# Performance work log

Hardware: AMD Instinct MI355X
Metric: run time of the kernel (lower is better)

Reference implementation:

```python
"""Two-layer hybrid decoder trunk with parallel gated token mixers.

Each layer:
  sub-layer 1 (token mixing, Griffin-style gated parallel merge):
    h = RMSNorm(x) * (1 + scale1(c)) + shift1(c)
    z = h @ W_in, one combined projection whose columns are partitioned into
        [pool-mixer input | MLA q-latent | MLA kv-latent | MLA shared rope key |
         gate logits branch A | gate logits branch B]
    A = causal multi-scale pooling mixer (windows 2/4/8/16, one per channel group)
    B = multi-head latent attention (low-rank q and kv, decoupled rotary key)
    m = sigmoid(gA) * (A @ P_A) + sigmoid(gB) * (B @ P_B)
    x = x + gate1(c) * (m @ W_out)
  sub-layer 2 (channel mixing):
    h = RMSNorm(x) * (1 + scale2(c)) + shift2(c)
    x = x + gate2(c) * (relu(h @ W1)^2 @ W2)
Final RMSNorm.

Inputs: x (BATCH, SEQ, D_MODEL) f32, c (BATCH, D_MODEL) f32,
        positions (BATCH, SEQ) int32, per-layer weights stacked on a leading DEPTH axis.
Output: (BATCH, SEQ, D_MODEL).
"""
import math
import jax, jax.numpy as jnp
from jax import lax
import numpy as np

D_MODEL = 1024
BATCH = 4
SEQ = 4096
DEPTH = 2

POOL_WINDOWS = (2, 4, 8, 16)
N_POOL_GROUPS = len(POOL_WINDOWS)
POOL_GROUP_DIM = D_MODEL // 8
POOL_DIM = N_POOL_GROUPS * POOL_GROUP_DIM

N_HEADS = D_MODEL // 128
QK_NOPE = 64
QK_ROPE = 32
V_DIM = 64
Q_LORA = 384
KV_LORA = 256
ROPE_THETA = 10000.0
ATTN_DIM = N_HEADS * V_DIM
Q_BLOCK = 128

D_FF = 4 * D_MODEL

N_MOD = 6
EPS = 1e-6

IN_SPLITS = (POOL_DIM, Q_LORA, KV_LORA, QK_ROPE, D_MODEL, D_MODEL)
D_IN = sum(IN_SPLITS)


def rms_norm(x, g):
    xf = x.astype(jnp.float32)
    y = xf * lax.rsqrt(jnp.mean(xf * xf, axis=-1, keepdims=True) + EPS)
    return y.astype(x.dtype) * g


def apply_rope(x, cos, sin):
    half = x.shape[-1] // 2
    x1, x2 = x[..., :half], x[..., half:]
    return jnp.concatenate([x1 * cos - x2 * sin, x2 * cos + x1 * sin], axis=-1)


def pool_mixer(u, w_pool, pool_scale):
    B, S, _ = u.shape
    t = jnp.arange(S)
    outs = []
    for g, w in enumerate(POOL_WINDOWS):
        ug = u[..., g * POOL_GROUP_DIM:(g + 1) * POOL_GROUP_DIM].astype(jnp.float32)
        cs = jnp.cumsum(ug, axis=1)
        lag = jnp.pad(cs, ((0, 0), (w, 0), (0, 0)))[:, :S]
        cnt = jnp.minimum(t + 1, w).astype(jnp.float32)[None, :, None]
        outs.append(((cs - lag) / cnt - ug).astype(u.dtype))
    p = jnp.stack(outs, axis=2)
    y = jnp.einsum('bsgc,gcd->bsgd', p, w_pool).reshape(B, S, POOL_DIM)
    return y * pool_scale


def mla(c_q_raw, c_kv_raw, k_rope_raw, q_norm_g, w_uq, kv_norm_g, w_uk, w_uv, cos, sin):
    B, S, _ = c_q_raw.shape
    c_q = rms_norm(c_q_raw, q_norm_g)
    q = jnp.einsum('bsr,rhd->bshd', c_q, w_uq)
    q_nope = q[..., :QK_NOPE]
    q_rope = apply_rope(q[..., QK_NOPE:], cos[:, :, None, :], sin[:, :, None, :])
    c_kv = rms_norm(c_kv_raw, kv_norm_g)
    k_nope = jnp.einsum('bsr,rhd->bhsd', c_kv, w_uk)
    v = jnp.einsum('bsr,rhd->bhsd', c_kv, w_uv)
    k_rope = apply_rope(k_rope_raw, cos, sin)

    nb = S // Q_BLOCK
    def to_blocks(a):
        d = a.shape[-1]
        return a.reshape(B, nb, Q_BLOCK, N_HEADS, d).transpose(1, 0, 3, 2, 4)
    qn_b = to_blocks(q_nope)
    qr_b = to_blocks(q_rope)
    starts = jnp.arange(nb, dtype=jnp.int32) * Q_BLOCK
    key_pos = jnp.arange(S, dtype=jnp.int32)
    scale = 1.0 / math.sqrt(QK_NOPE + QK_ROPE)
    neg = jnp.finfo(jnp.float32).min

    def attend(args):
        qn, qr, start = args
        s = (jnp.einsum('bhqd,bhkd->bhqk', qn, k_nope)
             + jnp.einsum('bhqd,bkd->bhqk', qr, k_rope)).astype(jnp.float32) * scale
        q_pos = start + jnp.arange(Q_BLOCK, dtype=jnp.int32)
        mask = q_pos[:, None] >= key_pos[None, :]
        p = jax.nn.softmax(jnp.where(mask, s, neg), axis=-1)
        return jnp.einsum('bhqk,bhkd->bhqd', p.astype(v.dtype), v)

    o = lax.map(attend, (qn_b, qr_b, starts))
    return o.transpose(1, 0, 3, 2, 4).reshape(B, S, ATTN_DIM)


def setup_inputs(seed: int = 0) -> dict:
    key = jax.random.key(seed)
    ks = jax.random.split(key, 24)
    f32 = jnp.float32

    def dense(k, shape, fan_in, mult=1.0):
        return jax.random.normal(k, shape, f32) * (mult * fan_in ** -0.5)

    def gain(k, shape):
        return 1.0 + 0.02 * jax.random.normal(k, shape, f32)

    x = jax.random.normal(ks[0], (BATCH, SEQ, D_MODEL), f32)
    c = jax.random.normal(ks[1], (BATCH, D_MODEL), f32)
    offsets = jax.random.randint(ks[2], (BATCH, 1), 0, 1024, dtype=jnp.int32)
    positions = offsets + jnp.arange(SEQ, dtype=jnp.int32)[None, :]
    return {
        "x": x,
        "c": c,
        "positions": positions,
        "ln1_g": gain(ks[3], (DEPTH, D_MODEL)),
        "ln2_g": gain(ks[4], (DEPTH, D_MODEL)),
        "w_ada": dense(ks[5], (DEPTH, D_MODEL, N_MOD * D_MODEL), D_MODEL, 0.5),
        "b_ada": 0.01 * jax.random.normal(ks[6], (DEPTH, N_MOD * D_MODEL), f32),
        "w_in": dense(ks[7], (DEPTH, D_MODEL, D_IN), D_MODEL),
        "q_norm_g": gain(ks[8], (DEPTH, Q_LORA)),
        "w_uq": dense(ks[9], (DEPTH, Q_LORA, N_HEADS, QK_NOPE + QK_ROPE), Q_LORA),
        "kv_norm_g": gain(ks[10], (DEPTH, KV_LORA)),
        "w_uk": dense(ks[11], (DEPTH, KV_LORA, N_HEADS, QK_NOPE), KV_LORA),
        "w_uv": dense(ks[12], (DEPTH, KV_LORA, N_HEADS, V_DIM), KV_LORA),
        "w_pool": dense(ks[13], (DEPTH, N_POOL_GROUPS, POOL_GROUP_DIM, POOL_GROUP_DIM), POOL_GROUP_DIM),
        "pool_scale": gain(ks[14], (DEPTH, POOL_DIM)),
        "p_pool": dense(ks[15], (DEPTH, POOL_DIM, D_MODEL), POOL_DIM),
        "p_attn": dense(ks[16], (DEPTH, ATTN_DIM, D_MODEL), ATTN_DIM),
        "w_out": dense(ks[17], (DEPTH, D_MODEL, D_MODEL), D_MODEL),
        "w_ff1": dense(ks[18], (DEPTH, D_MODEL, D_FF), D_MODEL),
        "w_ff2": dense(ks[19], (DEPTH, D_FF, D_MODEL), D_FF),
        "final_g": gain(ks[20], (D_MODEL,)),
    }


def reference(x, c, positions, ln1_g, ln2_g, w_ada, b_ada, w_in, q_norm_g, w_uq,
              kv_norm_g, w_uk, w_uv, w_pool, pool_scale, p_pool, p_attn, w_out,
              w_ff1, w_ff2, final_g):
    inv_freq = ROPE_THETA ** (-jnp.arange(0, QK_ROPE, 2, dtype=jnp.float32) / QK_ROPE)
    ang = positions.astype(jnp.float32)[..., None] * inv_freq
    cos = jnp.cos(ang).astype(x.dtype)
    sin = jnp.sin(ang).astype(x.dtype)
    c_act = jax.nn.silu(c)
    cuts = np.cumsum(IN_SPLITS)[:-1].tolist()

    for l in range(DEPTH):
        mod = c_act @ w_ada[l] + b_ada[l]
        sh1, sc1, g1, sh2, sc2, g2 = [m[:, None, :] for m in jnp.split(mod, N_MOD, axis=-1)]

        h = rms_norm(x, ln1_g[l]) * (1.0 + sc1) + sh1
        z = h @ w_in[l]
        u_pool, c_q_raw, c_kv_raw, k_rope_raw, gz_a, gz_b = jnp.split(z, cuts, axis=-1)
        y_a = pool_mixer(u_pool, w_pool[l], pool_scale[l]) @ p_pool[l]
        y_b = mla(c_q_raw, c_kv_raw, k_rope_raw, q_norm_g[l], w_uq[l], kv_norm_g[l],
                  w_uk[l], w_uv[l], cos, sin) @ p_attn[l]
        merged = jax.nn.sigmoid(gz_a) * y_a + jax.nn.sigmoid(gz_b) * y_b
        x = x + g1 * (merged @ w_out[l])

        h2 = rms_norm(x, ln2_g[l]) * (1.0 + sc2) + sh2
        x = x + g2 * (jnp.square(jax.nn.relu(h2 @ w_ff1[l])) @ w_ff2[l])

    return rms_norm(x, final_g)
```

## Files before the change

kernel.hip:

```cpp
#include <hip/hip_runtime.h>
#include <hip/hip_cooperative_groups.h>
#include <cstdio>
#include <cstdint>
namespace cg = cooperative_groups;

#ifndef NAIVE_GEMM
#define NAIVE_GEMM 0
#endif
#ifndef NAIVE_ATTN
#define NAIVE_ATTN 0
#endif
#ifndef PHASE_MASK
#define PHASE_MASK 0xFFFFFFu
#endif
#define PEN(k) ((PHASE_MASK >> (k)) & 1u)
#ifndef CG_SYNC
#define CG_SYNC 0
#endif
#ifndef PROBE_MASK
#define PROBE_MASK 0u
#endif
#ifndef MULTI_LAUNCH
#define MULTI_LAUNCH 0
#endif
// ... 313 lines not shown
    bf16_t* F;
    __device__ __forceinline__ void operator()(const acc_t& acc, int brow, int bcol, int wr, int wc, int fr, int fq) const {
        EPI_ROWS { const size_t row = EPI_ROW;
#pragma unroll
            for (int bj = 0; bj < 2; ++bj) { const int col = bcol + bj * 128 + wc * 32 + 8 * fq; f32x4 v0 = acc[ai][bj][m][0], v1 = acc[ai][bj][m][1];
#pragma unroll
                for (int j = 0; j < 4; ++j) { const float r0 = fmaxf(v0[j], 0.f), r1 = fmaxf(v1[j], 0.f); v0[j] = r0 * r0; v1[j] = r1 * r1; }
                u32x4 w; w.x = pk2(v0[0], v0[1]); w.y = pk2(v0[2], v0[3]); w.z = pk2(v1[0], v1[1]); w.w = pk2(v1[2], v1[3]);
                *(u32x4*)(F + row * DFF + col) = w; } }
    }
};
struct EpiPoolP {
    bf16_t* AB; const float* scale;
    __device__ __forceinline__ void operator()(const acc_t& acc, int brow, int bcol, int wr, int wc, int fr, int fq) const {
        f32x4 sc0[2], sc1[2];
#pragma unroll
        for (int bj = 0; bj < 2; ++bj) { const int col = bcol + bj * 128 + wc * 32 + 8 * fq; sc0[bj] = *(const f32x4*)(scale + col); sc1[bj] = *(const f32x4*)(scale + col + 4); }
        EPI_ROWS { const size_t row = EPI_ROW;
#pragma unroll
            for (int bj = 0; bj < 2; ++bj) { const int col = bcol + bj * 128 + wc * 32 + 8 * fq; const f32x4 v0 = acc[ai][bj][m][0] * sc0[bj], v1 = acc[ai][bj][m][1] * sc1[bj];
                u32x4 w; w.x = pk2(v0[0], v0[1]); w.y = pk2(v0[2], v0[3]); w.z = pk2(v1[0], v1[1]); w.w = pk2(v1[2], v1[3]); *(u32x4*)(AB + row * 1024 + col) = w; } }
    }
};
struct EpiKP {
    bf16_t* Kk; const float* rstd;
    __device__ __forceinline__ void operator()(const acc_t& acc, int brow, int bcol, int wr, int wc, int fr, int fq) const {
        EPI_ROWS { const size_t row = EPI_ROW; const float rs = rstd[row];
#pragma unroll
            for (int bj = 0; bj < 2; ++bj) { const int col = bcol + bj * 128 + wc * 32 + 8 * fq; const f32x4 v0 = acc[ai][bj][m][0] * rs, v1 = acc[ai][bj][m][1] * rs;
                u32x4 w; w.x = pk2(v0[0], v0[1]); w.y = pk2(v0[2], v0[3]); w.z = pk2(v1[0], v1[1]); w.w = pk2(v1[2], v1[3]);
                *(u32x4*)(Kk + row * 768 + (col >> 6) * 96 + (col & 63)) = w; } }
    }
};
struct EpiPool {
    bf16_t* AB; const float* scale;
    __device__ __forceinline__ void operator()(const acc_t& acc, int brow, int bcol, int wr, int wc, int fr, int fq) const {
        EPI_ROWS { const size_t row = EPI_ROW;
            EPI_COLS { const int col = EPI_COL; const f32x4 v = acc[ai][bj][m][n] * *(const f32x4*)(scale + col); u32x2 w; w.x = pk2(v[0], v[1]); w.y = pk2(v[2], v[3]);
                *(u32x2*)(AB + row * 1024 + col) = w; } }
    }
};
struct EpiQ {
    bf16_t* Q; const float *rstd, *cs, *sn;
    __device__ __forceinline__ void operator()(const acc_t& acc, int brow, int bcol, int wr, int wc, int fr, int fq) const {
        EPI_ROWS { const size_t row = EPI_ROW; const float rs = rstd[row] * QSCALE;
            const f32x4 c4 = *(const f32x4*)(cs + row * 16 + fq * 4), s4 = *(const f32x4*)(sn + row * 16 + fq * 4);
#pragma unroll
            for (int bj = 0; bj < 2; ++bj) { const int col0 = bcol + bj * 128 + wc * 32; f32x4 v0 = acc[ai][bj][m][0] * rs, v1 = acc[ai][bj][m][1] * rs;
                if (((col0 >> 5) % 3) == 2) { const f32x4 r0 = v0 * c4 - v1 * s4, r1 = v1 * c4 + v0 * s4; v0 = r0; v1 = r1; }
                u32x2 w; w.x = pk2(v0[0], v0[1]); w.y = pk2(v0[2], v0[3]); *(u32x2*)(Q + row * 768 + col0 + fq * 4) = w;
                w.x = pk2(v1[0], v1[1]); w.y = pk2(v1[2], v1[3]); *(u32x2*)(Q + row * 768 + col0 + 16 + fq * 4) = w; } }
    }
};
struct EpiKV {
    bf16_t *Kk, *Vt; const float* rstd;
    __device__ __forceinline__ void operator()(const acc_t& acc, int brow, int bcol, int wr, int wc, int fr, int fq) const {
        EPI_ROWS { const size_t row = EPI_ROW; const float rs = rstd[row];
            EPI_COLS { const int col = EPI_COL; const f32x4 v = acc[ai][bj][m][n] * rs;
                if (col < 512) { u32x2 w; w.x = pk2(v[0], v[1]); w.y = pk2(v[2], v[3]); *(u32x2*)(Kk + row * 768 + (col >> 6) * 96 + (col & 63)) = w; }
                else { const size_t bb = row >> 12, s0_ = row & 4095, s = (s0_ & ~(size_t)12) | ((s0_ & 4) << 1) | ((s0_ & 8) >> 1); bf16_t* vp = Vt + (bb * 512 + (col - 512)) * 4096 + s;
                    vp[0] = (bf16_t)f2bf(v[0]); vp[4096] = (bf16_t)f2bf(v[1]); vp[8192] = (bf16_t)f2bf(v[2]); vp[12288] = (bf16_t)f2bf(v[3]); } } }
    }
};
struct EpiMerge1 {
    float* TMP; const bf16_t* GA;
    __device__ __forceinline__ void operator()(const acc_t& acc, int brow, int bcol, int wr, int wc, int fr, int fq) const {
        EPI_ROWS { const size_t row = EPI_ROW;
            EPI_COLS { const int col = EPI_COL; const u32x2 g = *(const u32x2*)(GA + row * 1024 + col); const f32x4 v = acc[ai][bj][m][n];
                f32x4 o; o[0] = sigmoidf(bflo(g.x)) * v[0]; o[1] = sigmoidf(bfhi(g.x)) * v[1]; o[2] = sigmoidf(bflo(g.y)) * v[2]; o[3] = sigmoidf(bfhi(g.y)) * v[3];
                *(f32x4*)(TMP + row * 1024 + col) = o; } }
    }
};
struct EpiMerge2 {
    const float* TMP; const bf16_t* GB; bf16_t* MRG;
    __device__ __forceinline__ void operator()(const acc_t& acc, int brow, int bcol, int wr, int wc, int fr, int fq) const {
        EPI_ROWS { const size_t row = EPI_ROW;
            EPI_COLS { const int col = EPI_COL; const u32x2 g = *(const u32x2*)(GB + row * 1024 + col); const f32x4 v = acc[ai][bj][m][n]; const f32x4 t = *(const f32x4*)(TMP + row * 1024 + col);
                f32x4 o; o[0] = t[0] + sigmoidf(bflo(g.x)) * v[0]; o[1] = t[1] + sigmoidf(bfhi(g.x)) * v[1]; o[2] = t[2] + sigmoidf(bflo(g.y)) * v[2]; o[3] = t[3] + sigmoidf(bfhi(g.y)) * v[3];
                u32x2 w; w.x = pk2(o[0], o[1]); w.y = pk2(o[2], o[3]); *(u32x2*)(MRG + row * 1024 + col) = w; } }
    }
};
struct EpiMergeDual {
    const bf16_t *GA, *GB; bf16_t* MRG;
    static __device__ __forceinline__ float em(float g) { return __expf(-fminf(fmaxf(g, -30.f), 30.f)); }
    __device__ __forceinline__ void mid(acc_t& acc, int brow, int bcol, int wr, int wc, int fr, int fq) const {
        asm volatile("" : "+v"(fr), "+v"(fq));
        EPI_ROWS { const size_t row = EPI_ROW;
            EPI_COLS { const int col = EPI_COL; const u32x2 ga = *(const u32x2*)(GA + row * 1024 + col), gb = *(const u32x2*)(GB + row * 1024 + col);
                f32x4 r; r[0] = (1.f + em(bflo(gb.x))) * __builtin_amdgcn_rcpf(1.f + em(bflo(ga.x))); r[1] = (1.f + em(bfhi(gb.x))) * __builtin_amdgcn_rcpf(1.f + em(bfhi(ga.x)));
                r[2] = (1.f + em(bflo(gb.y))) * __builtin_amdgcn_rcpf(1.f + em(bflo(ga.y))); r[3] = (1.f + em(bfhi(gb.y))) * __builtin_amdgcn_rcpf(1.f + em(bfhi(ga.y)));
                acc[ai][bj][m][n] *= r; }
            asm volatile("" ::: "memory"); }
    }
    __device__ __forceinline__ void operator()(const acc_t& acc, int brow, int bcol, int wr, int wc, int fr, int fq) const {
        EPI_ROWS { const size_t row = EPI_ROW;
            EPI_COLS { const int col = EPI_COL; const u32x2 gb = *(const u32x2*)(GB + row * 1024 + col); const f32x4 v = acc[ai][bj][m][n];
                f32x4 o; o[0] = v[0] * __builtin_amdgcn_rcpf(1.f + em(bflo(gb.x))); o[1] = v[1] * __builtin_amdgcn_rcpf(1.f + em(bfhi(gb.x)));
                o[2] = v[2] * __builtin_amdgcn_rcpf(1.f + em(bflo(gb.y))); o[3] = v[3] * __builtin_amdgcn_rcpf(1.f + em(bfhi(gb.y)));
                u32x2 w; w.x = pk2(o[0], o[1]); w.y = pk2(o[2], o[3]); *(u32x2*)(MRG + row * 1024 + col) = w; } }
    }
};
struct EpiMergeDualP {
    const bf16_t *GA, *GB; bf16_t* MRG;
    static __device__ __forceinline__ float em(float g) { return __expf(-fminf(fmaxf(g, -30.f), 30.f)); }
    static __device__ __forceinline__ float ratio(float gb, float ga) { return (1.f + em(gb)) * __builtin_amdgcn_rcpf(1.f + em(ga)); }
    __device__ __forceinline__ void mid(acc_t& acc, int brow, int bcol, int wr, int wc, int fr, int fq) const {
        asm volatile("" : "+v"(fr), "+v"(fq));
#pragma unroll
        for (int ai = 0; ai < 2; ++ai) {
            u32x4 ga[4][2], gb[4][2];
#pragma unroll
            for (int m = 0; m < 4; ++m) { const size_t row = EPI_ROW;
#pragma unroll
                for (int bj = 0; bj < 2; ++bj) { const int col = bcol + bj * 128 + wc * 32 + 8 * fq; ga[m][bj] = __builtin_nontemporal_load((const u32x4*)(GA + row * 1024 + col)); gb[m][bj] = *(const u32x4*)(GB + row * 1024 + col); } }
#pragma unroll
            for (int m = 0; m < 4; ++m)
#pragma unroll
                for (int bj = 0; bj < 2; ++bj) { const u32x4 a = ga[m][bj], b = gb[m][bj];
                    f32x4 r0, r1; r0[0] = ratio(bflo(b.x), bflo(a.x)); r0[1] = ratio(bfhi(b.x), bfhi(a.x)); r0[2] = ratio(bflo(b.y), bflo(a.y)); r0[3] = ratio(bfhi(b.y), bfhi(a.y));
                    r1[0] = ratio(bflo(b.z), bflo(a.z)); r1[1] = ratio(bfhi(b.z), bfhi(a.z)); r1[2] = ratio(bflo(b.w), bflo(a.w)); r1[3] = ratio(bfhi(b.w), bfhi(a.w));
                    acc[ai][bj][m][0] *= r0; acc[ai][bj][m][1] *= r1; }
            asm volatile("" ::: "memory");
        }
    }
    static __device__ __forceinline__ float sg(float g) { return __builtin_amdgcn_rcpf(1.f + em(g)); }
    __device__ __forceinline__ void operator()(const acc_t& acc, int brow, int bcol, int wr, int wc, int fr, int fq) const {
        EPI_ROWS { const size_t row = EPI_ROW;
#pragma unroll
            for (int bj = 0; bj < 2; ++bj) { const int col = bcol + bj * 128 + wc * 32 + 8 * fq; const u32x4 b = __builtin_nontemporal_load((const u32x4*)(GB + row * 1024 + col)); const f32x4 v0 = acc[ai][bj][m][0], v1 = acc[ai][bj][m][1];
                u32x4 w; w.x = pk2(v0[0] * sg(bflo(b.x)), v0[1] * sg(bfhi(b.x))); w.y = pk2(v0[2] * sg(bflo(b.y)), v0[3] * sg(bfhi(b.y)));
                w.z = pk2(v1[0] * sg(bflo(b.z)), v1[1] * sg(bfhi(b.z))); w.w = pk2(v1[2] * sg(bflo(b.w)), v1[3] * sg(bfhi(b.w)));
                *(u32x4*)(MRG + row * 1024 + col) = w; } }
    }
};
struct EpiRes {
    const float* xin; float* xout; const float* gate;
    __device__ __forceinline__ void operator()(const acc_t& acc, int brow, int bcol, int wr, int wc, int fr, int fq) const {
        const float* gb = gate + (size_t)(brow >> 12) * NMOD;
        EPI_ROWS { const size_t row = EPI_ROW;
            EPI_COLS { const int col = EPI_COL; const f32x4 g = *(const f32x4*)(gb + col); const f32x4 xi = __builtin_nontemporal_load((const f32x4*)(xin + row * 1024 + col));
                *(f32x4*)(xout + row * 1024 + col) = xi + g * acc[ai][bj][m][n]; } }
    }
};
template <int MODE, bool PL = false> struct EpiResNorm {
    const float* xin; float* xout; const float* gate; const float* ng; const float* nshift; const float* nscale; bf16_t* H; float* slots; unsigned* cnt; unsigned char* lds; int widx;
    __device__ __forceinline__ void operator()(acc_t& acc, int brow, int bcol, int wr, int wc, int fr, int fq) const {
        const int b = brow >> 12, pm = brow >> 8, pn = bcol >> 8;
        const float* gb = gate + (size_t)b * NMOD;
        float* P = (float*)lds; float* S = (float*)(lds + 4096);
        const int lane = fq * 16 + fr;
        EPI_ROWS { const size_t row = EPI_ROW; float sq = 0.f;
            EPI_COLS { const int col = PL ? (bcol + bj * 128 + wc * 32 + fq * 8 + n * 4) : EPI_COL; const f32x4 g = *(const f32x4*)(gb + col); const f32x4 xi = *(const f32x4*)(xin + row * 1024 + col);
                const f32x4 v = xi + g * acc[ai][bj][m][n]; acc[ai][bj][m][n] = v; sq += (v[0] * v[0] + v[1] * v[1]) + (v[2] * v[2] + v[3] * v[3]); }
            sq += __shfl_xor(sq, 16); sq += __shfl_xor(sq, 32);
            if (fq == 0) P[(ai * 128 + wr * 64 + m * 16 + fr) * 4 + wc] = sq; }
        __syncthreads();
        if (widx < 4) {
            const int r = widx * 64 + lane; const f32x4 pp = *(const f32x4*)(P + r * 4);
            __hip_atomic_store(slots + ((size_t)(brow + r) * 4 + pn), (pp[0] + pp[1]) + (pp[2] + pp[3]), __ATOMIC_RELAXED, __HIP_MEMORY_SCOPE_AGENT);
            asm volatile("s_waitcnt vmcnt(0)" ::: "memory");
            if (lane == 0) __hip_atomic_fetch_add(cnt + 64 * pm, 1u, __ATOMIC_RELAXED, __HIP_MEMORY_SCOPE_AGENT);
        }
        if (widx == 0) {
            unsigned sp = 0;
            while ((unsigned)__builtin_amdgcn_readfirstlane((int)__hip_atomic_load(cnt + 64 * pm, __ATOMIC_RELAXED, __HIP_MEMORY_SCOPE_AGENT)) < 16u) { __builtin_amdgcn_s_sleep(2); if (++sp > (1u << 22)) break; }
            __builtin_amdgcn_fence(__ATOMIC_ACQUIRE, "agent");
        }
        asm volatile("s_waitcnt vmcnt(0) lgkmcnt(0)" ::: "memory");
        __syncthreads();
        if (widx < 4) {
            const int r = widx * 64 + lane; const float* sl = slots + (size_t)(brow + r) * 4; float t = 0.f;
#pragma unroll
            for (int q = 0; q < 4; ++q) t += __hip_atomic_load(sl + q, __ATOMIC_RELAXED, __HIP_MEMORY_SCOPE_AGENT);
            S[r] = rsqrtf(t * (1.0f / 1024.0f) + EPS);
        }
        __syncthreads();
        f32x4 gsv[2][2], shv[2][2];
#pragma unroll
        for (int bj = 0; bj < 2; ++bj)
#pragma unroll
            for (int n = 0; n < 2; ++n) { const int col = PL ? (bcol + bj * 128 + wc * 32 + fq * 8 + n * 4) : EPI_COL; const f32x4 g4 = *(const f32x4*)(ng + col);
                if (MODE == 0) { gsv[bj][n] = g4 * (*(const f32x4*)(nscale + (size_t)b * NMOD + col) + 1.0f); shv[bj][n] = *(const f32x4*)(nshift + (size_t)b * NMOD + col); }
                else { gsv[bj][n] = g4; shv[bj][n] = g4; } }
        EPI_ROWS { const size_t row = EPI_ROW; const float rs = S[ai * 128 + wr * 64 + m * 16 + fr];
#pragma unroll
            for (int bj = 0; bj < 2; ++bj) { u32x2 wh[2];
#pragma unroll
// ... 39 lines not shown
    const int widx = p.widx;
    const int tid = opaque_tid(widx), wave = widx, lane = tid & 63;
    float* scr = (float*)(shm + wave * 16384);
    unsigned char* wb = p.ws + WS_W;
    const int gw = blockIdx.x * 8 + wave, NGW = gridDim.x * 8;
    constexpr int I_IN = 16 * 101, I_UQ = 6 * 24, I_UK = 4 * 16, I_UV = 4 * 16, I_POOL = 32, I_PA = 8 * 32, I_PB = 8 * 32, I_OUT = 16 * 32, I_FF1 = 16 * 128, I_FF2 = 64 * 32;
    constexpr int NITEMS = I_IN + I_UQ + I_UK + I_UV + I_POOL + I_PA + I_PB + I_OUT + I_FF1 + I_FF2;
    for (int it = gw; it < NITEMS; it += NGW) {
        int r = it;
        if (r < I_FF1) { transpose_item(p.w_ff1 + (size_t)l * 1024 * 4096, 4096, (bf16_t*)(wb + W_FF1), 1024, (r / 128) * 64, (r % 128) * 32, 0, 0, nullptr, scr, lane); continue; } r -= I_FF1;
        if (r < I_FF2) { transpose_item(p.w_ff2 + (size_t)l * 4096 * 1024, 1024, (bf16_t*)(wb + W_FF2), 4096, (r / 32) * 64, (r % 32) * 32, 0, 0, nullptr, scr, lane); continue; } r -= I_FF2;
        if (r < I_IN) { transpose_item(p.w_in + (size_t)l * 1024 * 3232, 3232, (bf16_t*)(wb + W_IN), 1024, (r / 101) * 64, (r % 101) * 32, 0, 0, nullptr, scr, lane); continue; } r -= I_IN;
        if (r < I_OUT) { transpose_item(p.w_out + (size_t)l * 1024 * 1024, 1024, (bf16_t*)(wb + W_OUT), 1024, (r / 32) * 64, (r % 32) * 32, 0, 0, nullptr, scr, lane); continue; } r -= I_OUT;
        if (r < I_PA) { transpose_item(p.p_pool + (size_t)l * 512 * 1024, 1024, (bf16_t*)(wb + W_PA), 512, (r / 32) * 64, (r % 32) * 32, 0, 0, nullptr, scr, lane); continue; } r -= I_PA;
        if (r < I_PB) { transpose_item(p.p_attn + (size_t)l * 512 * 1024, 1024, (bf16_t*)(wb + W_PB), 512, (r / 32) * 64, (r % 32) * 32, 0, 0, nullptr, scr, lane); continue; } r -= I_PB;
        if (r < I_UQ) { transpose_item(p.w_uq + (size_t)l * 384 * 768, 768, (bf16_t*)(wb + W_UQ), 384, (r / 24) * 64, (r % 24) * 32, 0, 0, p.q_norm_g + l * 384, scr, lane); continue; } r -= I_UQ;
        if (r < I_UK) { transpose_item(p.w_uk + (size_t)l * 256 * 512, 512, (bf16_t*)(wb + W_UKV), 256, (r / 16) * 64, (r % 16) * 32, 0, 0, p.kv_norm_g + l * 256, scr, lane); continue; } r -= I_UK;
        if (r < I_UV) { transpose_item(p.w_uv + (size_t)l * 256 * 512, 512, (bf16_t*)(wb + W_UKV), 256, (r / 16) * 64, (r % 16) * 32, 512, 0, p.kv_norm_g + l * 256, scr, lane); continue; } r -= I_UV;
        { const int g = r / 8, q = r % 8;
          transpose_item(p.w_pool + ((size_t)l * 4 + g) * 128 * 128, 128, (bf16_t*)(wb + W_POOL), 512, (q / 4) * 64, (q % 4) * 32, g * 128, g * 128, nullptr, scr, lane); }
    }
    const int gt = blockIdx.x * 512 + tid, NGT = gridDim.x * 512;
    unsigned zz = 0u; asm volatile("" : "+v"(zz)); const u32x4 z4 = {zz, zz, zz, zz};
    for (int i = gt; i < 96 * 1024 / 8; i += NGT) *(u32x4*)((bf16_t*)(wb + W_IN) + (size_t)3232 * 1024 + (size_t)i * 8) = z4;
    for (int i = gt; i < 512 * 512 / 8; i += NGT) { const int row = i / 64, col = (i % 64) * 8; if ((row >> 7) != (col >> 7)) *(u32x4*)((bf16_t*)(wb + W_POOL) + (size_t)row * 512 + col) = z4; }
}

__device__ __forceinline__ void phase_mod_partials(const Params& p, unsigned char* shm) {
    const int widx = p.widx;
    const int tid = opaque_tid(widx), wave = widx, lane = tid & 63;
    float* MODP = (float*)(p.ws + WS_MODP);
    float* cact = (float*)shm;
    __syncthreads();
#pragma unroll
    for (int q = 0; q < 8; ++q) { const float cv = p.c[tid + 512 * q]; cact[tid + 512 * q] = cv * sigmoidf(cv); }
    __syncthreads();
    const int NGW = gridDim.x * 8;
    for (int u = wave * gridDim.x + blockIdx.x; u < 2 * 96 * 8; u += NGW) {
        const int l = u / 768, r = u % 768, cgp = r / 8, kc = r % 8, col = cgp * 64 + lane;
        const float* w = p.w_ada + ((size_t)l * 1024 + kc * 128) * NMOD + col;
        float a0 = 0.f, a1 = 0.f, a2 = 0.f, a3 = 0.f;
#pragma unroll 1
        for (int k0 = 0; k0 < 128; k0 += 32) {
            float wv[32];
#pragma unroll
            for (int k = 0; k < 32; ++k) wv[k] = __builtin_nontemporal_load(w + (size_t)(k0 + k) * NMOD);
#pragma unroll
            for (int k = 0; k < 32; ++k) { const int kk = kc * 128 + k0 + k;
                a0 += cact[kk] * wv[k]; a1 += cact[1024 + kk] * wv[k]; a2 += cact[2048 + kk] * wv[k]; a3 += cact[3072 + kk] * wv[k]; }
        }
        float* o = MODP + ((size_t)(l * 8 + kc) * 4) * NMOD + col;
        o[0] = a0; o[NMOD] = a1; o[2 * NMOD] = a2; o[3 * NMOD] = a3;
    }
    float* COS = (float*)(p.ws + WS_COS); float* SIN = (float*)(p.ws + WS_SIN);
    const int gt = blockIdx.x * 512 + tid, NGT = gridDim.x * 512;
    for (int i = gt; i < T * 16; i += NGT) {
        const int t = i >> 4, k = i & 15;
        const float inv = powf(10000.0f, -(float)(2 * k) / 32.0f);
        const float ang = (float)p.pos[t] * inv;
        COS[i] = cosf(ang); SIN[i] = sinf(ang);
    }
}
__device__ __forceinline__ void phase_mod_final(const Params& p) {
    const int widx = p.widx;
    const float* MODP = (const float*)(p.ws + WS_MODP); float* MOD = (float*)(p.ws + WS_MOD);
    const int gt = blockIdx.x * 512 + opaque_tid(widx), NGT = gridDim.x * 512;
    for (int i = gt; i < 2 * 4 * NMOD; i += NGT) {
        const int l = i / (4 * NMOD), b = (i / NMOD) & 3, n = i % NMOD;
        float s = p.b_ada[l * NMOD + n];
#pragma unroll
        for (int kc = 0; kc < 8; ++kc) s += MODP[((size_t)(l * 8 + kc) * 4 + b) * NMOD + n];
        MOD[i] = s;
    }
}

__device__ __forceinline__ void phase_norm(const float* __restrict__ xin, const float* __restrict__ g, const float* __restrict__ shift, const float* __restrict__ scale  , bf16_t* __restrict__ H, int widx) {
    const int tid = opaque_tid(widx), wave = widx, lane = tid & 63;
    const int gw = blockIdx.x * 8 + wave, NGW = gridDim.x * 8;
    for (int r0 = gw * 8; r0 < T; r0 += NGW * 8) {
        const int b = r0 >> 12;
        f32x4 gs[4], sh[4];
#pragma unroll
        for (int j = 0; j < 4; ++j) { const int col = 4 * lane + 256 * j; gs[j] = *(const f32x4*)(g + col) * (*(const f32x4*)(scale + (size_t)b * NMOD + col) + 1.0f); sh[j] = *(const f32x4*)(shift + (size_t)b * NMOD + col); }
        for (int i = 0; i < 8; ++i) {
            const size_t row = r0 + i; f32x4 v[4]; float s = 0.f;
#pragma unroll
            for (int j = 0; j < 4; ++j) { v[j] = __builtin_nontemporal_load((const f32x4*)(xin + row * 1024 + 4 * lane + 256 * j)); s += (v[j][0] * v[j][0] + v[j][1] * v[j][1]) + (v[j][2] * v[j][2] + v[j][3] * v[j][3]); }
            const float rstd = rsqrtf(wave_sum(s) * (1.0f / 1024.0f) + EPS);
#pragma unroll
            for (int j = 0; j < 4; ++j) { const f32x4 o = v[j] * rstd * gs[j] + sh[j]; u32x2 w; w.x = pk2(o[0], o[1]); w.y = pk2(o[2], o[3]); *(u32x2*)(H + row * 1024 + 4 * lane + 256 * j) = w; }
        }
    }
}
__device__ __forceinline__ void phase_final_norm(float* __restrict__ x, const float* __restrict__ g, int widx) {
    const int tid = opaque_tid(widx), wave = widx, lane = tid & 63;
    const int gw = blockIdx.x * 8 + wave, NGW = gridDim.x * 8;
    f32x4 gs[4];
#pragma unroll
    for (int j = 0; j < 4; ++j) gs[j] = *(const f32x4*)(g + 4 * lane + 256 * j);
    for (int row = gw; row < T; row += NGW) {
        f32x4 v[4]; float s = 0.f;
#pragma unroll
        for (int j = 0; j < 4; ++j) { v[j] = *(const f32x4*)(x + (size_t)row * 1024 + 4 * lane + 256 * j); s += (v[j][0] * v[j][0] + v[j][1] * v[j][1]) + (v[j][2] * v[j][2] + v[j][3] * v[j][3]); }
        const float rstd = rsqrtf(wave_sum(s) * (1.0f / 1024.0f) + EPS);
#pragma unroll
        for (int j = 0; j < 4; ++j) *(f32x4*)(x + (size_t)row * 1024 + 4 * lane + 256 * j) = v[j] * rstd * gs[j];
    }
}

__device__ __forceinline__ void phase_prep(const Params& p, unsigned char* shm) {
    const int widx = p.widx;
    const int tid = opaque_tid(widx), wave = widx, lane = tid & 63;
    const bf16_t* ZA = (const bf16_t*)(p.ws + WS_ZA); bf16_t* P = (bf16_t*)(p.ws + WS_P); bf16_t* Kk = (bf16_t*)(p.ws + WS_K);
    float* RSQ = (float*)(p.ws + WS_RSQ); float* RSKV = (float*)(p.ws + WS_RSKV);
    const float* COS = (const float*)(p.ws + WS_COS); const float* SIN = (const float*)(p.ws + WS_SIN);
    unsigned* tile = (unsigned*)shm;
    for (int t0 = blockIdx.x * 64; t0 < T; t0 += gridDim.x * 64) {
        const int s0 = t0 & 4095;
        __syncthreads();
#pragma unroll
        for (int r = 0; r < 10; ++r) { const int i = tid + 512 * r, row = i >> 6, c8 = (i & 63) * 8;
            u32x4 v = {0u, 0u, 0u, 0u};
            if (s0 - 16 + row >= 0) v = *(const u32x4*)(ZA + (size_t)(t0 - 16 + row) * ZA_LD + c8);
            *(u32x4*)(tile + row * 256 + (c8 >> 1)) = v; }
        {
            const int i8 = lane >> 3, sub = lane & 7; const size_t t = t0 + wave * 8 + i8; const bf16_t* z = ZA + t * ZA_LD;
            u32x4 qv[6], kv[4];
#pragma unroll
            for (int r = 0; r < 6; ++r) qv[r] = *(const u32x4*)(z + ZC_Q + (sub + 8 * r) * 8);
#pragma unroll
            for (int r = 0; r < 4; ++r) kv[r] = *(const u32x4*)(z + ZC_KV + (sub + 8 * r) * 8);
            float sq = 0.f, sk = 0.f;
#pragma unroll
            for (int r = 0; r < 6; ++r)
#pragma unroll
                for (int e = 0; e < 4; ++e) { const float a = bflo(qv[r][e]), b = bfhi(qv[r][e]); sq += a * a + b * b; }
#pragma unroll
            for (int r = 0; r < 4; ++r)
#pragma unroll
                for (int e = 0; e < 4; ++e) { const float a = bflo(kv[r][e]), b = bfhi(kv[r][e]); sk += a * a + b * b; }
            sq += __shfl_xor(sq, 1); sq += __shfl_xor(sq, 2); sq += __shfl_xor(sq, 4);
            sk += __shfl_xor(sk, 1); sk += __shfl_xor(sk, 2); sk += __shfl_xor(sk, 4);
            if (sub == 0) { RSQ[t] = rsqrtf(sq * (1.0f / 384.0f) + EPS); RSKV[t] = rsqrtf(sk * (1.0f / 256.0f) + EPS); }
            {
                const u32x4 xa0 = *(const u32x4*)(z + ZC_KR), xa1 = *(const u32x4*)(z + ZC_KR + 8), xb0 = *(const u32x4*)(z + ZC_KR + 16), xb1 = *(const u32x4*)(z + ZC_KR + 24);
                f32x4 c4[4], s4[4];
#pragma unroll
                for (int q = 0; q < 4; ++q) { c4[q] = *(const f32x4*)(COS + t * 16 + 4 * q); s4[q] = *(const f32x4*)(SIN + t * 16 + 4 * q); }
                u32x4 lo0, lo1, hi0, hi1;
#define ROPE2(XA, XB, e, k) { const float c0 = c4[(k) >> 2][(k) & 3], c1 = c4[((k) + 1) >> 2][((k) + 1) & 3], n0 = s4[(k) >> 2][(k) & 3], n1 = s4[((k) + 1) >> 2][((k) + 1) & 3]; const float a0 = bflo(XA[e]), a1 = bfhi(XA[e]), b0 = bflo(XB[e]), b1 = bfhi(XB[e]); \
                              lo = pk2(a0 * c0 - b0 * n0, a1 * c1 - b1 * n1); hi = pk2(b0 * c0 + a0 * n0, b1 * c1 + a1 * n1); }
#pragma unroll
                for (int e = 0; e < 4; ++e) { unsigned lo, hi; ROPE2(xa0, xb0, e, 2 * e) lo0[e] = lo; hi0[e] = hi; }
#pragma unroll
                for (int e = 0; e < 4; ++e) { unsigned lo, hi; ROPE2(xa1, xb1, e, 8 + 2 * e) lo1[e] = lo; hi1[e] = hi; }
#undef ROPE2
                bf16_t* kd = Kk + t * 768 + sub * 96 + 64;
                *(u32x4*)(kd) = lo0; *(u32x4*)(kd + 8) = lo1; *(u32x4*)(kd + 16) = hi0; *(u32x4*)(kd + 24) = hi1;
            }
        }
        __syncthreads();
        {
            const int co = tid & 63, i0 = (tid >> 6) * 8, w = 2 << (co >> 4);
            float sm[8];
#pragma unroll
            for (int e = 0; e < 8; ++e) sm[e] = 0.f;
            for (int j = 1; j <= w; ++j) { const u32x4 v = *(const u32x4*)(tile + (16 + i0 - j) * 256 + co * 4);
#pragma unroll
                for (int e = 0; e < 4; ++e) { sm[2 * e] += bflo(v[e]); sm[2 * e + 1] += bfhi(v[e]); } }
#pragma unroll
            for (int i = 0; i < 8; ++i) {
                const u32x4 v = *(const u32x4*)(tile + (16 + i0 + i) * 256 + co * 4), o = *(const u32x4*)(tile + (16 + i0 + i - w) * 256 + co * 4);
                const int sidx = s0 + i0 + i; const float rc = 1.0f / (float)(sidx + 1 < w ? sidx + 1 : w);
                u32x4 ow;
#pragma unroll
                for (int e = 0; e < 4; ++e) { const float vl = bflo(v[e]), vh = bfhi(v[e]); sm[2 * e] += vl - bflo(o[e]); sm[2 * e + 1] += vh - bfhi(o[e]);
                    ow[e] = pk2(sm[2 * e] * rc - vl, sm[2 * e + 1] * rc - vh); }
                *(u32x4*)(P + (size_t)(t0 + i0 + i) * 512 + 8 * co) = ow;
            }
        }
    }
}

#if !NAIVE_ATTN
#define ATT_SCHED do {} while (0)
#define ATT_MFMA(a, b, c) __builtin_amdgcn_mfma_f32_32x32x16_bf16(a, b, c, 0, 0, 0)
#define ATT_WAIT_V(n) asm volatile("s_waitcnt vmcnt(" #n ")" ::: "memory")
#define ATT_BAR do { __builtin_amdgcn_s_barrier(); asm volatile("" ::: "memory"); } while (0)
constexpr int ATT_STAGE = 24576, ATT_VOFF = 16384;
template <bool MASK>
__device__ __forceinline__ void attn_unit(const unsigned char* kb, const unsigned char* vb, int xr, int g2, const bf16x8 (&qf)[6], f32x16& sc, f32x16& sn, f32x16& o0, f32x16& o1,
                                          float& mrow, float& lsum, int kbase, int qrow, int hh) {
#define KFRAG(s) (*(const bf16x8*)(kb + ((((2 * (s)) + hh) ^ xr) << 4)))
#define VFRAG(dt, st) (*(const bf16x8*)(vb + (((((dt) * 8) + g2 + 2 * (st)) ^ xr) << 4)))
    const f32x16 zero16 = {0.f, 0.f, 0.f, 0.f, 0.f, 0.f, 0.f, 0.f, 0.f, 0.f, 0.f, 0.f, 0.f, 0.f, 0.f, 0.f};
    bf16x8 ka = KFRAG(0), kaN;
    kaN = KFRAG(1);
    sn = ATT_MFMA(ka, qf[0], zero16);
    ka = KFRAG(2);
    sn = ATT_MFMA(kaN, qf[1], sn);
    if (MASK) {
#pragma unroll
        for (int i = 0; i < 16; ++i) { const int key = kbase + (i & 3) + 8 * (i >> 2) + 4 * hh; if (key > qrow) sc[i] = -1e30f; }
    }
    float mx = fmaxf(sc[0], sc[1]);
#pragma unroll
    for (int i = 2; i < 16; ++i) mx = fmaxf(mx, sc[i]);
    ATT_SCHED;
    kaN = KFRAG(3);
    sn = ATT_MFMA(ka, qf[2], sn);
    ka = KFRAG(4);
    sn = ATT_MFMA(kaN, qf[3], sn);
    mx = fmaxf(mx, __shfl_xor(mx, 32));
    const bool grow = mx > mrow + 8.0f;
    if (__builtin_amdgcn_ballot_w64(grow) != 0ull) {
        const float mref = grow ? mx : mrow, alpha = __builtin_amdgcn_exp2f(mrow - mref); mrow = mref;
        lsum *= alpha;
#pragma unroll
        for (int i = 0; i < 16; ++i) { o0[i] *= alpha; o1[i] *= alpha; }
    }
    const float mnew = mrow;
    float ps = 0.f;
#pragma unroll
    for (int i = 0; i < 8; ++i) { sc[i] = __builtin_amdgcn_exp2f(sc[i] - mnew); ps += sc[i]; }
    u32x4 w0; w0.x = pk2(sc[0], sc[1]); w0.y = pk2(sc[2], sc[3]); w0.z = pk2(sc[4], sc[5]); w0.w = pk2(sc[6], sc[7]);
    ATT_SCHED;
    kaN = KFRAG(5);
    sn = ATT_MFMA(ka, qf[4], sn);
    const bf16x8 va = VFRAG(0, 0), vc = VFRAG(1, 0), vb2 = VFRAG(0, 1), vd = VFRAG(1, 1);
    sn = ATT_MFMA(kaN, qf[5], sn);
#pragma unroll
    for (int i = 8; i < 16; ++i) { sc[i] = __builtin_amdgcn_exp2f(sc[i] - mnew); ps += sc[i]; }
    u32x4 w1; w1.x = pk2(sc[8], sc[9]); w1.y = pk2(sc[10], sc[11]); w1.z = pk2(sc[12], sc[13]); w1.w = pk2(sc[14], sc[15]);
    lsum += ps;
    ATT_SCHED;
    const bf16x8 p0 = __builtin_bit_cast(bf16x8, w0), p1 = __builtin_bit_cast(bf16x8, w1);
    o0 = ATT_MFMA(va, p0, o0);
    o1 = ATT_MFMA(vc, p0, o1);
    o0 = ATT_MFMA(vb2, p1, o0);
    o1 = ATT_MFMA(vd, p1, o1);
#undef KFRAG
#undef VFRAG
}

__device__ __forceinline__ void phase_attn(const Params& p, unsigned char* shm) {
    const int widx = p.widx;
    const bf16_t* Q = (const bf16_t*)(p.ws + WS_Q); const bf16_t* Kg = (const bf16_t*)(p.ws + WS_K); const bf16_t* Vt = (const bf16_t*)(p.ws + WS_VT); bf16_t* AB = (bf16_t*)(p.ws + WS_AB);
    const int tid = opaque_tid(widx), wave = widx, lane = tid & 63, r = lane & 31, hh = lane >> 5, xr = r & 15;
    int kgo[2], vgo;
#pragma unroll
    for (int _i = 0; _i < 2; ++_i) { const int R = 8 * wave + 4 * _i + (lane >> 4), L = (lane & 15) ^ (R & 15); kgo[_i] = R * 768 + (L < 12 ? L : 0) * 8; }
    { const int R = 4 * wave + (lane >> 4), C = (lane & 15) ^ (R & 15), d = R + 32 * (C >> 3), c = C & 7; vgo = d * 4096 + c * 8; }
#define ATT_ISSUE(t) do { unsigned char* _st = shm + ((t) % 6) * ATT_STAGE; const char* _kg = (const char*)(kbase_g + (size_t)(t) * 64 * 768); const char* _vg = (const char*)(vbase_g + (size_t)(t) * 64); \
        asm volatile("" : "+s"(_kg), "+s"(_vg));        \
        unsigned _k0 = (unsigned)kgo[0] * 2u, _k1 = (unsigned)kgo[1] * 2u, _v0 = (unsigned)vgo * 2u; asm volatile("" : "+v"(_k0), "+v"(_k1), "+v"(_v0));     \
        __builtin_amdgcn_global_load_lds((const unsigned*)(_kg + _k0), (unsigned*)(_st + wave * 2048), 16, 0, 0); \
        __builtin_amdgcn_global_load_lds((const unsigned*)(_kg + _k1), (unsigned*)(_st + wave * 2048 + 1024), 16, 0, 0); \
        __builtin_amdgcn_global_load_lds((const unsigned*)(_vg + _v0), (unsigned*)(_st + ATT_VOFF + wave * 1024), 16, 0, 0); } while (0)
    for (int u = blockIdx.x; u < 256; u += gridDim.x) {
        int gdx = gridDim.x; asm volatile("" : "+s"(gdx));
        const int uu = (gdx == 256) ? ((u & 7) * 32 + (u >> 3)) : u;
        const int b = uu >> 6, h = (uu >> 3) & 7, x = uu & 7;
        const bf16_t* kbase_g = Kg + (size_t)(b * 4096) * 768 + h * 96;
        const bf16_t* vbase_g = Vt + (size_t)(b * 512 + h * 64) * 4096;
        for (int half = 0; half < 2; ++half) {
            const int qb = half == 0 ? 15 - x : x, q0 = qb * 256, nkt = (q0 + 256) / 64;
            const int qrow = q0 + wave * 32 + r, qmax = q0 + wave * 32 + 31;
            const bf16_t* qp = Q + (size_t)(b * 4096 + qrow) * 768 + h * 96 + hh * 8;
            bf16x8 qf[6];
#pragma unroll
            for (int s = 0; s < 6; ++s) qf[s] = *(const bf16x8*)(qp + 16 * s);
            ATT_WAIT_V(0); __syncthreads();
            ATT_ISSUE(0); ATT_ISSUE(1); ATT_ISSUE(2); ATT_ISSUE(3);
            f32x16 o0, o1, sc, sd;
#pragma unroll
            for (int i = 0; i < 16; ++i) { o0[i] = 0.f; o1[i] = 0.f; sc[i] = 0.f; sd[i] = 0.f; }
            float mrow = -1e30f, lsum = 0.f;
            ATT_WAIT_V(0); ATT_BAR;
            {
                const unsigned char* kb = shm + r * 256;
#pragma unroll
                for (int s = 0; s < 6; ++s) { const bf16x8 ka = *(const bf16x8*)(kb + (((2 * s + hh) ^ xr) << 4)); sc = ATT_MFMA(ka, qf[s], sc); }
            }
#define ATT_PAIR_HEAD() \
                const int ta = 2 * it, k0 = ta * 64; \
                if (ta + 3 < nkt) asm volatile("s_waitcnt vmcnt(3) lgkmcnt(0)" ::: "memory"); else asm volatile("s_waitcnt vmcnt(0) lgkmcnt(0)" ::: "memory"); \
                ATT_BAR; \
                if (ta + 4 < nkt) ATT_ISSUE(ta + 4); \
                if (ta + 5 < nkt) ATT_ISSUE(ta + 5); \
                const unsigned char* sta = shm + (ta % 6) * ATT_STAGE + r * 256; \
                const unsigned char* stb = shm + ((ta + 1) % 6) * ATT_STAGE + r * 256; \
                const unsigned char* stc2 = shm + ((ta + 2) % 6) * ATT_STAGE + r * 256;
            int it = 0;
            for (; it < nkt / 2 - 2; ++it) {
                ATT_PAIR_HEAD()
                attn_unit<false>(sta + 32 * 256, sta + ATT_VOFF, xr, hh, qf, sc, sd, o0, o1, mrow, lsum, k0, qrow, hh);
                attn_unit<false>(stb, sta + ATT_VOFF, xr, 4 + hh, qf, sd, sc, o0, o1, mrow, lsum, k0 + 32, qrow, hh);
                attn_unit<false>(stb + 32 * 256, stb + ATT_VOFF, xr, hh, qf, sc, sd, o0, o1, mrow, lsum, k0 + 64, qrow, hh);
                attn_unit<false>(stc2, stb + ATT_VOFF, xr, 4 + hh, qf, sd, sc, o0, o1, mrow, lsum, k0 + 96, qrow, hh);
            }
            for (; it < nkt / 2; ++it) {
                ATT_PAIR_HEAD()
                if (k0 <= qmax) attn_unit<true>(sta + 32 * 256, sta + ATT_VOFF, xr, hh, qf, sc, sd, o0, o1, mrow, lsum, k0, qrow, hh);
                if (k0 + 32 <= qmax) attn_unit<true>(stb, sta + ATT_VOFF, xr, 4 + hh, qf, sd, sc, o0, o1, mrow, lsum, k0 + 32, qrow, hh);
                if (k0 + 64 <= qmax) attn_unit<true>(stb + 32 * 256, stb + ATT_VOFF, xr, hh, qf, sc, sd, o0, o1, mrow, lsum, k0 + 64, qrow, hh);
                if (k0 + 96 <= qmax) attn_unit<true>(stc2, stb + ATT_VOFF, xr, 4 + hh, qf, sd, sc, o0, o1, mrow, lsum, k0 + 96, qrow, hh);
            }
#undef ATT_PAIR_HEAD
            const float inv = 1.0f / (lsum + __shfl_xor(lsum, 32));
            bf16_t* op = AB + (size_t)(b * 4096 + qrow) * 1024 + 512 + h * 64 + 4 * hh;
#pragma unroll
            for (int g = 0; g < 4; ++g) { u32x2 w; w.x = pk2(o0[4 * g] * inv, o0[4 * g + 1] * inv); w.y = pk2(o0[4 * g + 2] * inv, o0[4 * g + 3] * inv); *(u32x2*)(op + 8 * g) = w;
                w.x = pk2(o1[4 * g] * inv, o1[4 * g + 1] * inv); w.y = pk2(o1[4 * g + 2] * inv, o1[4 * g + 3] * inv); *(u32x2*)(op + 32 + 8 * g) = w; }
        }
    }
#undef ATT_ISSUE
}
#else
__device__ __forceinline__ void phase_attn(const Params& p, unsigned char* shm) {
    const int widx = p.widx;
    const bf16_t* Q = (const bf16_t*)(p.ws + WS_Q); const bf16_t* Kg = (const bf16_t*)(p.ws + WS_K); const bf16_t* Vt = (const bf16_t*)(p.ws + WS_VT); bf16_t* AB = (bf16_t*)(p.ws + WS_AB);
    const int tid = opaque_tid(widx), wave = widx, lane = tid & 63;
    const int gw = blockIdx.x * 8 + wave, NGW = gridDim.x * 8;
    for (int u = gw; u < T * 8; u += NGW) {
        const int t = u >> 3, h = u & 7, b = t >> 12, s = t & 4095;
        const bf16_t* qp = Q + (size_t)t * 768 + h * 96;
        float m = -1e30f, l = 0.f, o = 0.f;
        for (int k0 = 0; k0 <= s; k0 += 64) {
            const int key = k0 + lane; float sc = -1e30f;
            if (key <= s) { const bf16_t* kp = Kg + (size_t)(b * 4096 + key) * 768 + h * 96; float a = 0.f; for (int d = 0; d < 96; ++d) a += bf2f(qp[d]) * bf2f(kp[d]); sc = a; }
            float mx = sc;
#pragma unroll
            for (int off = 1; off < 64; off <<= 1) mx = fmaxf(mx, __shfl_xor(mx, off));
            const float mnew = fmaxf(m, mx), alpha = exp2f(m - mnew); m = mnew;
            const float pr = exp2f(sc - mnew);
            l = l * alpha + wave_sum(pr); o *= alpha;
            for (int j = 0; j < 64; ++j) { const float pj = __shfl(pr, j); if (k0 + j <= s) { const int kj = k0 + j, kp = (kj & ~12) | ((kj & 4) << 1) | ((kj & 8) >> 1); o += pj * bf2f(Vt[(size_t)(b * 512 + h * 64 + lane) * 4096 + kp]); } }
        }
        AB[(size_t)t * 1024 + 512 + h * 64 + lane] = (bf16_t)f2bf(o / l);
    }
}
// ... 189 lines not shown
```

Measured before the change: 1.400 ms.

## Use exp2/fmed3 gate math, batch norm row loads, simplify attention load addressing

Three unrelated micro-edits. The sigmoid-ratio helper in the merge epilogues now uses a native exp2 with a single clamp via fmed3, replacing expf and separate min/max. The RMSNorm phase now loads four rows at once before reducing, so more memory requests are in flight per wave at the cost of more registers. The attention async-load macro drops the asm register-pinning barriers and uses plain pointer arithmetic, which may change how the compiler places the address calculations.

```diff
diff --git a/kernel.hip b/kernel.hip
--- a/kernel.hip
+++ b/kernel.hip
@@ -419,7 +419,7 @@
 };
 struct EpiMergeDual {
     const bf16_t *GA, *GB; bf16_t* MRG;
-    static __device__ __forceinline__ float em(float g) { return __expf(-fminf(fmaxf(g, -30.f), 30.f)); }
+    static __device__ __forceinline__ float em(float g) { return __builtin_amdgcn_exp2f(__builtin_amdgcn_fmed3f(g, -30.f, 30.f) * -1.4426950408889634f); }
     __device__ __forceinline__ void mid(acc_t& acc, int brow, int bcol, int wr, int wc, int fr, int fq) const {
         asm volatile("" : "+v"(fr), "+v"(fq));
         EPI_ROWS { const size_t row = EPI_ROW;
@@ -439,7 +439,7 @@
 };
 struct EpiMergeDualP {
     const bf16_t *GA, *GB; bf16_t* MRG;
-    static __device__ __forceinline__ float em(float g) { return __expf(-fminf(fmaxf(g, -30.f), 30.f)); }
+    static __device__ __forceinline__ float em(float g) { return __builtin_amdgcn_exp2f(__builtin_amdgcn_fmed3f(g, -30.f, 30.f) * -1.4426950408889634f); }
     static __device__ __forceinline__ float ratio(float gb, float ga) { return (1.f + em(gb)) * __builtin_amdgcn_rcpf(1.f + em(ga)); }
     __device__ __forceinline__ void mid(acc_t& acc, int brow, int bcol, int wr, int wc, int fr, int fq) const {
         asm volatile("" : "+v"(fr), "+v"(fq));
@@ -645,13 +645,20 @@
         f32x4 gs[4], sh[4];
 #pragma unroll
         for (int j = 0; j < 4; ++j) { const int col = 4 * lane + 256 * j; gs[j] = *(const f32x4*)(g + col) * (*(const f32x4*)(scale + (size_t)b * NMOD + col) + 1.0f); sh[j] = *(const f32x4*)(shift + (size_t)b * NMOD + col); }
-        for (int i = 0; i < 8; ++i) {
-            const size_t row = r0 + i; f32x4 v[4]; float s = 0.f;
-#pragma unroll
-            for (int j = 0; j < 4; ++j) { v[j] = __builtin_nontemporal_load((const f32x4*)(xin + row * 1024 + 4 * lane + 256 * j)); s += (v[j][0] * v[j][0] + v[j][1] * v[j][1]) + (v[j][2] * v[j][2] + v[j][3] * v[j][3]); }
-            const float rstd = rsqrtf(wave_sum(s) * (1.0f / 1024.0f) + EPS);
-#pragma unroll
-            for (int j = 0; j < 4; ++j) { const f32x4 o = v[j] * rstd * gs[j] + sh[j]; u32x2 w; w.x = pk2(o[0], o[1]); w.y = pk2(o[2], o[3]); *(u32x2*)(H + row * 1024 + 4 * lane + 256 * j) = w; }
+        for (int i = 0; i < 8; i += 4) {
+            const size_t row = r0 + i; f32x4 v[4][4]; float s[4];
+#pragma unroll
+            for (int q = 0; q < 4; ++q)
+#pragma unroll
+                for (int j = 0; j < 4; ++j) v[q][j] = __builtin_nontemporal_load((const f32x4*)(xin + (row + q) * 1024 + 4 * lane + 256 * j));
+#pragma unroll
+            for (int q = 0; q < 4; ++q) { s[q] = 0.f;
+#pragma unroll
+                for (int j = 0; j < 4; ++j) s[q] += (v[q][j][0] * v[q][j][0] + v[q][j][1] * v[q][j][1]) + (v[q][j][2] * v[q][j][2] + v[q][j][3] * v[q][j][3]); }
+#pragma unroll
+            for (int q = 0; q < 4; ++q) { const float rstd = rsqrtf(wave_sum(s[q]) * (1.0f / 1024.0f) + EPS);
+#pragma unroll
+                for (int j = 0; j < 4; ++j) { const f32x4 o = v[q][j] * rstd * gs[j] + sh[j]; u32x2 w; w.x = pk2(o[0], o[1]); w.y = pk2(o[2], o[3]); *(u32x2*)(H + (row + q) * 1024 + 4 * lane + 256 * j) = w; } }
         }
     }
 }
@@ -814,12 +821,10 @@
 #pragma unroll
     for (int _i = 0; _i < 2; ++_i) { const int R = 8 * wave + 4 * _i + (lane >> 4), L = (lane & 15) ^ (R & 15); kgo[_i] = R * 768 + (L < 12 ? L : 0) * 8; }
     { const int R = 4 * wave + (lane >> 4), C = (lane & 15) ^ (R & 15), d = R + 32 * (C >> 3), c = C & 7; vgo = d * 4096 + c * 8; }
-#define ATT_ISSUE(t) do { unsigned char* _st = shm + ((t) % 6) * ATT_STAGE; const char* _kg = (const char*)(kbase_g + (size_t)(t) * 64 * 768); const char* _vg = (const char*)(vbase_g + (size_t)(t) * 64); \
-        asm volatile("" : "+s"(_kg), "+s"(_vg));        \
-        unsigned _k0 = (unsigned)kgo[0] * 2u, _k1 = (unsigned)kgo[1] * 2u, _v0 = (unsigned)vgo * 2u; asm volatile("" : "+v"(_k0), "+v"(_k1), "+v"(_v0));     \
-        __builtin_amdgcn_global_load_lds((const unsigned*)(_kg + _k0), (unsigned*)(_st + wave * 2048), 16, 0, 0); \
-        __builtin_amdgcn_global_load_lds((const unsigned*)(_kg + _k1), (unsigned*)(_st + wave * 2048 + 1024), 16, 0, 0); \
-        __builtin_amdgcn_global_load_lds((const unsigned*)(_vg + _v0), (unsigned*)(_st + ATT_VOFF + wave * 1024), 16, 0, 0); } while (0)
+#define ATT_ISSUE(t) do { unsigned char* _st = shm + ((t) % 6) * ATT_STAGE; const bf16_t* _kg = kbase_g + (size_t)(t) * 64 * 768; const bf16_t* _vg = vbase_g + (size_t)(t) * 64; \
+        __builtin_amdgcn_global_load_lds((const unsigned*)(_kg + kgo[0]), (unsigned*)(_st + wave * 2048), 16, 0, 0); \
+        __builtin_amdgcn_global_load_lds((const unsigned*)(_kg + kgo[1]), (unsigned*)(_st + wave * 2048 + 1024), 16, 0, 0); \
+        __builtin_amdgcn_global_load_lds((const unsigned*)(_vg + vgo), (unsigned*)(_st + ATT_VOFF + wave * 1024), 16, 0, 0); } while (0)
     for (int u = blockIdx.x; u < 256; u += gridDim.x) {
         int gdx = gridDim.x; asm volatile("" : "+s"(gdx));
         const int uu = (gdx == 256) ? ((u & 7) * 32 + (u >> 3)) : u;
```

New measurement: 1.387 ms. About the same (-0.9%).
